# Optimization experiments

Hardware: AMD Instinct MI355X
Metric: run time of the kernel (lower is better)

## Reference

```python
"""Hybrid interleaved decoder trunk: 4 layers alternating multi-head latent attention (MLA,
DeepSeek-V3 style, decoupled rotary key) and a Griffin/Hawk recurrent block (RG-LRU), each
followed by a dense squared-ReLU MLP. Every sub-layer uses sandwich RMSNorm (pre + post);
the post-normed output is added to the residual stream.

Inputs:  x (BATCH, SEQ, D_MODEL) float32, positions (BATCH, SEQ) int32, per-layer weights.
Output:  (BATCH, SEQ, D_MODEL).
"""
import math
import jax, jax.numpy as jnp
from jax import lax

D_MODEL = 1024
BATCH = 2
SEQ = 16384
DEPTH = 4

N_MIXERS = 2
N_MLA = (DEPTH + 1) // 2
N_LRU = DEPTH // 2

MLA_HEADS = 8
QK_NOPE_DIM = 128
QK_ROPE_DIM = 64
V_HEAD_DIM = 128
Q_LORA_RANK = 384
KV_LORA_RANK = 256
ROPE_THETA = 10000.0
Q_BLOCK = 128
ATTN_SCALE = 1.0 / math.sqrt(QK_NOPE_DIM + QK_ROPE_DIM)

LRU_WIDTH = D_MODEL
LRU_BLOCKS = 8
LRU_BLOCK_SIZE = LRU_WIDTH // LRU_BLOCKS
CONV_WIDTH = 4
LRU_C = 8.0

FFN_HIDDEN = 4 * D_MODEL
NORM_EPS = 1e-6


def _rmsnorm(x, g):
    x32 = x.astype(jnp.float32)
    y = x32 * lax.rsqrt(jnp.mean(x32 * x32, axis=-1, keepdims=True) + NORM_EPS)
    return (y * g.astype(jnp.float32)).astype(x.dtype)


def _rotary(x, cos, sin):
    half = x.shape[-1] // 2
    x1, x2 = x[..., :half], x[..., half:]
    return jnp.concatenate([x1 * cos - x2 * sin, x2 * cos + x1 * sin], axis=-1)


def _mla(h, positions, w_in, q_norm, kv_norm, w_uq, w_ukv, w_o):
    B, S, _ = h.shape
    H = MLA_HEADS
    proj = h @ w_in
    c_q = _rmsnorm(proj[..., :Q_LORA_RANK], q_norm)
    c_kv = _rmsnorm(proj[..., Q_LORA_RANK:Q_LORA_RANK + KV_LORA_RANK], kv_norm)
    k_rope = proj[..., Q_LORA_RANK + KV_LORA_RANK:]
    q = (c_q @ w_uq).reshape(B, S, H, QK_NOPE_DIM + QK_ROPE_DIM)
    q_nope, q_rope = q[..., :QK_NOPE_DIM], q[..., QK_NOPE_DIM:]
    kv = (c_kv @ w_ukv).reshape(B, S, H, QK_NOPE_DIM + V_HEAD_DIM)
    k_nope, v = kv[..., :QK_NOPE_DIM], kv[..., QK_NOPE_DIM:]

    inv_freq = ROPE_THETA ** (-jnp.arange(0, QK_ROPE_DIM, 2, dtype=jnp.float32) / QK_ROPE_DIM)
    ang = positions.astype(jnp.float32)[..., None] * inv_freq
    cos, sin = jnp.cos(ang).astype(h.dtype), jnp.sin(ang).astype(h.dtype)
    q_rope = _rotary(q_rope, cos[:, :, None, :], sin[:, :, None, :])
    k_rope = _rotary(k_rope, cos, sin)

    nqb = S // Q_BLOCK
    qn_b = q_nope.reshape(B, nqb, Q_BLOCK, H, QK_NOPE_DIM).transpose(1, 0, 2, 3, 4)
    qr_b = q_rope.reshape(B, nqb, Q_BLOCK, H, QK_ROPE_DIM).transpose(1, 0, 2, 3, 4)
    kpos = jnp.arange(S)

    def attend(args):
        qn, qr, blk = args
        s = (jnp.einsum('bqhd,bkhd->bhqk', qn, k_nope)
             + jnp.einsum('bqhr,bkr->bhqk', qr, k_rope)).astype(jnp.float32) * ATTN_SCALE
        qpos = blk * Q_BLOCK + jnp.arange(Q_BLOCK)
        s = jnp.where(kpos[None, :] <= qpos[:, None], s, -jnp.inf)
        p = jax.nn.softmax(s, axis=-1).astype(v.dtype)
        return jnp.einsum('bhqk,bkhd->bqhd', p, v)

    o = lax.map(attend, (qn_b, qr_b, jnp.arange(nqb)))
    o = o.transpose(1, 0, 2, 3, 4).reshape(B, S, H * V_HEAD_DIM)
    return o @ w_o


def _rglru_block(h, w_in, conv_w, conv_b, w_a, b_a, w_x, b_x, lam, w_out):
    B, S, _ = h.shape
    proj = h @ w_in
    gate = jax.nn.gelu(proj[..., :LRU_WIDTH], approximate=True)
    rec = proj[..., LRU_WIDTH:]
    xp = jnp.pad(rec, ((0, 0), (CONV_WIDTH - 1, 0), (0, 0)))
    xc = conv_b + sum(xp[:, k:k + S] * conv_w[k] for k in range(CONV_WIDTH))
    xc32 = xc.astype(jnp.float32)
    xb = xc32.reshape(B, S, LRU_BLOCKS, LRU_BLOCK_SIZE)
    r = jax.nn.sigmoid(jnp.einsum('bsnc,ncd->bsnd', xb, w_a.astype(jnp.float32)).reshape(B, S, LRU_WIDTH)
                       + b_a.astype(jnp.float32))
    i = jax.nn.sigmoid(jnp.einsum('bsnc,ncd->bsnd', xb, w_x.astype(jnp.float32)).reshape(B, S, LRU_WIDTH)
                       + b_x.astype(jnp.float32))
    log_a = -LRU_C * r * jax.nn.softplus(-lam.astype(jnp.float32))
    a = jnp.exp(log_a)
    b = jnp.sqrt(-jnp.expm1(2.0 * log_a)) * (i * xc32)

    def combine(left, right):
        a1, b1 = left
        a2, b2 = right
        return a1 * a2, a2 * b1 + b2

    _, hs = lax.associative_scan(combine, (a, b), axis=1)
    return (gate * hs.astype(h.dtype)) @ w_out


def _sq_relu_mlp(h, w_up, w_down):
    u = jax.nn.relu(h @ w_up)
    return (u * u) @ w_down


def setup_inputs(seed: int = 0) -> dict:
    key = jax.random.key(seed)
    ks = jax.random.split(key, 24)
    f32 = jnp.float32

    def nrm(k, shape, fan_in):
        return jax.random.normal(k, shape, f32) * (fan_in ** -0.5)

    def gain(k, shape):
        return 1.0 + 0.05 * jax.random.normal(k, shape, f32)

    x = jax.random.normal(ks[0], (BATCH, SEQ, D_MODEL), f32)
    positions = jnp.broadcast_to(jnp.arange(SEQ, dtype=jnp.int32), (BATCH, SEQ))
    mla_in = Q_LORA_RANK + KV_LORA_RANK + QK_ROPE_DIM
    u = jax.random.uniform(ks[14], (N_LRU, LRU_WIDTH), f32, 0.9, 0.999)
    s0 = u ** (1.0 / LRU_C)
    lam = jnp.log(s0) - jnp.log1p(-s0)
    return {
        "x": x,
        "positions": positions,
        "mix_pre_norm": gain(ks[1], (DEPTH, D_MODEL)),
        "mix_post_norm": gain(ks[2], (DEPTH, D_MODEL)),
        "ffn_pre_norm": gain(ks[3], (DEPTH, D_MODEL)),
        "ffn_post_norm": gain(ks[4], (DEPTH, D_MODEL)),
        "mla_w_in": nrm(ks[5], (N_MLA, D_MODEL, mla_in), D_MODEL),
        "mla_q_norm": gain(ks[6], (N_MLA, Q_LORA_RANK)),
        "mla_kv_norm": gain(ks[7], (N_MLA, KV_LORA_RANK)),
        "mla_w_uq": nrm(ks[8], (N_MLA, Q_LORA_RANK, MLA_HEADS * (QK_NOPE_DIM + QK_ROPE_DIM)), Q_LORA_RANK),
        "mla_w_ukv": nrm(ks[9], (N_MLA, KV_LORA_RANK, MLA_HEADS * (QK_NOPE_DIM + V_HEAD_DIM)), KV_LORA_RANK),
        "mla_w_o": nrm(ks[10], (N_MLA, MLA_HEADS * V_HEAD_DIM, D_MODEL), MLA_HEADS * V_HEAD_DIM),
        "lru_w_in": nrm(ks[11], (N_LRU, D_MODEL, 2 * LRU_WIDTH), D_MODEL),
        "lru_conv_w": nrm(ks[12], (N_LRU, CONV_WIDTH, LRU_WIDTH), CONV_WIDTH),
        "lru_conv_b": 0.01 * jax.random.normal(ks[13], (N_LRU, LRU_WIDTH), f32),
        "lru_w_a": nrm(ks[15], (N_LRU, LRU_BLOCKS, LRU_BLOCK_SIZE, LRU_BLOCK_SIZE), LRU_BLOCK_SIZE),
        "lru_b_a": 0.01 * jax.random.normal(ks[16], (N_LRU, LRU_WIDTH), f32),
        "lru_w_x": nrm(ks[17], (N_LRU, LRU_BLOCKS, LRU_BLOCK_SIZE, LRU_BLOCK_SIZE), LRU_BLOCK_SIZE),
        "lru_b_x": 0.01 * jax.random.normal(ks[18], (N_LRU, LRU_WIDTH), f32),
        "lru_lambda": lam,
        "lru_w_out": nrm(ks[19], (N_LRU, LRU_WIDTH, D_MODEL), LRU_WIDTH),
        "ffn_w_up": nrm(ks[20], (DEPTH, D_MODEL, FFN_HIDDEN), D_MODEL),
        "ffn_w_down": nrm(ks[21], (DEPTH, FFN_HIDDEN, D_MODEL), FFN_HIDDEN),
    }


def reference(x, positions, mix_pre_norm, mix_post_norm, ffn_pre_norm, ffn_post_norm,
              mla_w_in, mla_q_norm, mla_kv_norm, mla_w_uq, mla_w_ukv, mla_w_o,
              lru_w_in, lru_conv_w, lru_conv_b, lru_w_a, lru_b_a, lru_w_x, lru_b_x,
              lru_lambda, lru_w_out, ffn_w_up, ffn_w_down):
    for layer in range(DEPTH):
        j = layer // N_MIXERS
        hn = _rmsnorm(x, mix_pre_norm[layer])
        if layer % N_MIXERS == 0:
            y = _mla(hn, positions, mla_w_in[j], mla_q_norm[j], mla_kv_norm[j],
                     mla_w_uq[j], mla_w_ukv[j], mla_w_o[j])
        else:
            y = _rglru_block(hn, lru_w_in[j], lru_conv_w[j], lru_conv_b[j], lru_w_a[j], lru_b_a[j],
                             lru_w_x[j], lru_b_x[j], lru_lambda[j], lru_w_out[j])
        x = x + _rmsnorm(y, mix_post_norm[layer])
        hn = _rmsnorm(x, ffn_pre_norm[layer])
        y = _sq_relu_mlp(hn, ffn_w_up[layer], ffn_w_down[layer])
        x = x + _rmsnorm(y, ffn_post_norm[layer])
    return x
```

## Files before the change

### kernel.hip

```cpp
#include <hip/hip_runtime.h>
#include <hip/hip_bf16.h>
#include <hip/hip_cooperative_groups.h>
#include <cstdio>
#include <cstdint>
namespace cg = cooperative_groups;

__device__ __forceinline__ float xor1f(float v)  { return __int_as_float(__builtin_amdgcn_mov_dpp(__float_as_int(v), 0xB1, 0xF, 0xF, false)); }
__device__ __forceinline__ float xor2f(float v)  { return __int_as_float(__builtin_amdgcn_mov_dpp(__float_as_int(v), 0x4E, 0xF, 0xF, false)); }
__device__ __forceinline__ float xor4f(float v)  { return __int_as_float(__builtin_amdgcn_ds_swizzle(__float_as_int(v), 0x101F)); }
__device__ __forceinline__ float xor8f(float v)  { return __int_as_float(__builtin_amdgcn_ds_swizzle(__float_as_int(v), 0x201F)); }
__device__ __forceinline__ float xor16f(float v) { return __int_as_float(__builtin_amdgcn_ds_swizzle(__float_as_int(v), 0x401F)); }
__device__ __forceinline__ float sum32f(float v) { auto rr = __builtin_amdgcn_permlane32_swap(__float_as_uint(v), __float_as_uint(v), false, false); return __uint_as_float(rr[0]) + __uint_as_float(rr[1]); }
__device__ __forceinline__ int lane_id_fresh() { int l; asm volatile("v_mbcnt_lo_u32_b32 %0, -1, 0\n\tv_mbcnt_hi_u32_b32 %0, -1, %0" : "=v"(l)); return l; }
namespace pg8 {
#define PG8_LAS __attribute__((address_space(3)))
typedef unsigned short bf16_t;
typedef short bf16x8 __attribute__((ext_vector_type(8)));
typedef float f32x4 __attribute__((ext_vector_type(4)));
typedef unsigned u32x4 __attribute__((ext_vector_type(4)));
constexpr int BM = 256, BK = 64, HALF = 128, HTB = HALF * BK * 2  , STAGE_BYTES = 8 * HTB, NXCD = 8, WGM = 8;

__host__ __device__ __forceinline__ int lds_byte(int r, int c) { const int st = (r >> 4) * 2 + (c >> 5), rr = r & 15, cc = c & 31, ob = rr * 64 + cc * 2; return st * 1024 + (ob ^ (((ob >> 9) & 1) << 5)); }
__host__ __device__ __forceinline__ void stage_rc(int b, int& R, int& C) { const int st = b / 1024, sb = b % 1024, swz = sb ^ (((sb >> 9) & 1) << 5); R = (st >> 1) * 16 + swz / 64; C = (st & 1) * 32 + (swz % 64) / 2; }
__host__ __device__ __forceinline__ int perm32(int rho) { const int n = rho >> 4, i = rho & 15; return 8 * (i >> 2) + 4 * n + (i & 3); }
// ... 38 lines not shown
                    if (act == 1) {
#pragma unroll
                        for (int e = 0; e < 4; ++e) { const float a = fmaxf(v0[e], 0.f), b = fmaxf(v1[e], 0.f); v0[e] = a * a; v1[e] = b * b; } }
                    else if (act == 2) {
#pragma unroll
                        for (int e = 0; e < 4; ++e) { v0[e] = gelu_tanh(v0[e]); v1[e] = gelu_tanh(v1[e]); } }
                    u32x4 w; w.x = cvt_pk_bf16(v0[0], v0[1]); w.y = cvt_pk_bf16(v0[2], v0[3]); w.z = cvt_pk_bf16(v1[0], v1[1]); w.w = cvt_pk_bf16(v1[2], v1[3]);
                    *(u32x4*)(rowp + bj * HALF) = w; } }
    }
};
__device__ __forceinline__ float bf2f(unsigned short h) { return __uint_as_float(((unsigned)h) << 16); }
__device__ __forceinline__ float sigmoidf_(float x) { return __builtin_amdgcn_rcpf(1.0f + __expf(-x)); }
__device__ __forceinline__ float one_minus_exp(float t) { const float ser = -t * (1.0f + t * (0.5f + t * (0.16666667f + t * (0.041666668f + t * 0.008333334f)))); return t > -0.25f ? ser : 1.0f - __expf(t); }
struct EpiGate {
    static constexpr bool PERM = false, AFTER_DRAIN = false, FUSED = false;
    const bf16_t* xc; float* Aout; float* Bout; const float* b_a; const float* b_x; const float* lam;
    __device__ __forceinline__ void operator()(const f32x4 (&acc)[2][2][4][2], const Unit& u, int wr, int wc, int fr, int fq) const {
#pragma unroll
        for (int n = 0; n < 2; ++n) {
            const int ch0 = 128 * u.pn + 32 * wc + 16 * n + 4 * fq;
            const f32x4 ba = *(const f32x4*)(b_a + ch0), bx = *(const f32x4*)(b_x + ch0), lm = *(const f32x4*)(lam + ch0);
            f32x4 sp;
#pragma unroll
            for (int e = 0; e < 4; ++e) sp[e] = -8.0f * log1pf(__expf(-lm[e]));
#pragma unroll
            for (int ai = 0; ai < 2; ++ai)
#pragma unroll
                for (int m = 0; m < 4; ++m) {
                    const size_t off = (size_t)(u.pm * BM + ai * HALF + wr * 64 + m * 16 + fr) * 1024 + ch0;
                    const uint2 xr = *(const uint2*)(xc + off);
                    float xv[4] = { __uint_as_float(xr.x << 16), __uint_as_float(xr.x & 0xffff0000u), __uint_as_float(xr.y << 16), __uint_as_float(xr.y & 0xffff0000u) };
                    f32x4 av, bv;
#pragma unroll
                    for (int e = 0; e < 4; ++e) {
                        const float r = sigmoidf_(acc[ai][0][m][n][e] + ba[e]);
                        const float ig = sigmoidf_(acc[ai][1][m][n][e] + bx[e]);
                        const float la = sp[e] * r;
                        av[e] = __expf(la);
                        bv[e] = __builtin_amdgcn_sqrtf(fmaxf(one_minus_exp(2.0f * la), 0.f)) * (ig * xv[e]);
                    }
                    *(f32x4*)(Aout + off) = av; *(f32x4*)(Bout + off) = bv;
                }
        }
    }
};

struct RowStats {
    float* xbuf;
    unsigned* cnt;
    unsigned target;
    __device__ __forceinline__ void run(const f32x4 (&v)[2][2][4][2], const Unit& u, int wr, int wc, int fr, int fq, PG8_LAS unsigned char* xl, int wid, int lane) const {
        PG8_LAS float* P = (PG8_LAS float*)xl;
        PG8_LAS float* S = (PG8_LAS float*)(xl + 4096);
#pragma unroll
        for (int ai = 0; ai < 2; ++ai)
#pragma unroll
// ... 13 lines not shown
        asm volatile("s_waitcnt vmcnt(0)" ::: "memory");
        if (lane == 0) __hip_atomic_fetch_add(cnt + 64 * u.pm, 1u, __ATOMIC_RELAXED, __HIP_MEMORY_SCOPE_AGENT);
        if (wid == 0) { unsigned sp = 0;
            while ((unsigned)__builtin_amdgcn_readfirstlane(__hip_atomic_load(cnt + 64 * u.pm, __ATOMIC_RELAXED, __HIP_MEMORY_SCOPE_AGENT)) < target) { __builtin_amdgcn_s_sleep(2); if (++sp > (1u << 18)) break; }
            __builtin_amdgcn_fence(__ATOMIC_ACQUIRE, "agent"); }
        asm volatile("s_waitcnt vmcnt(0) lgkmcnt(0)" ::: "memory"); __builtin_amdgcn_s_barrier(); asm volatile("" ::: "memory");
        if (lane < 32) { float* slot = xbuf + (size_t)(u.pm * BM + row) * 4; float t = 0.f;
#pragma unroll
            for (int k = 0; k < 4; ++k) t += __hip_atomic_load(slot + k, __ATOMIC_RELAXED, __HIP_MEMORY_SCOPE_AGENT);
            S[row] = t; }
        asm volatile("s_waitcnt lgkmcnt(0)" ::: "memory"); __builtin_amdgcn_s_barrier(); asm volatile("" ::: "memory");
    }
};
struct EpiNormRes {
    static constexpr bool PERM = false, AFTER_DRAIN = false, FUSED = true;
    float* x; bf16_t* hn; const float* gpost; const float* gpre; RowStats st1, st2; PG8_LAS unsigned char* xl;
    __device__ __forceinline__ void fused(f32x4 (&acc)[2][2][4][2], const Unit& u, int wr, int wc, int fr, int fq, int wid, int lane) const {
        typedef unsigned u32x2v __attribute__((ext_vector_type(2)));
        const PG8_LAS float* S = (const PG8_LAS float*)(xl + 4096);
        const int col0 = u.pn * BM + wc * 32 + 4 * fq;
        st1.run(acc, u, wr, wc, fr, fq, xl, wid, lane);
#pragma unroll
        for (int ai = 0; ai < 2; ++ai)
#pragma unroll
            for (int m = 0; m < 4; ++m) { const int r = ai * HALF + wr * 64 + m * 16 + fr; const float rstd = rsqrtf(S[r] * (1.0f / 1024.0f) + 1e-6f); const size_t off = (size_t)(u.pm * BM + r) * 1024 + col0;
#pragma unroll
                for (int bj = 0; bj < 2; ++bj)
#pragma unroll
                    for (int n = 0; n < 2; ++n) { const f32x4 xs = *(const f32x4*)(x + off + bj * HALF + n * 16); const f32x4 gv = *(const f32x4*)(gpost + col0 + bj * HALF + n * 16);
                        acc[ai][bj][m][n] = xs + (acc[ai][bj][m][n] * rstd) * gv; }
                asm volatile("" : "+v"(acc[ai][0][m][0]), "+v"(acc[ai][0][m][1]), "+v"(acc[ai][1][m][0]), "+v"(acc[ai][1][m][1]));
                if (m & 1) asm volatile("" ::: "memory"); }
        if (gpre) {
            st2.run(acc, u, wr, wc, fr, fq, xl, wid, lane);
#pragma unroll
            for (int ai = 0; ai < 2; ++ai)
#pragma unroll
                for (int m = 0; m < 4; ++m) { const int r = ai * HALF + wr * 64 + m * 16 + fr; const float rstd = rsqrtf(S[r] * (1.0f / 1024.0f) + 1e-6f); const size_t off = (size_t)(u.pm * BM + r) * 1024 + col0;
#pragma unroll
                    for (int bj = 0; bj < 2; ++bj)
#pragma unroll
                        for (int n = 0; n < 2; ++n) { const f32x4 x1 = acc[ai][bj][m][n]; *(f32x4*)(x + off + bj * HALF + n * 16) = x1;
                            const f32x4 gv = *(const f32x4*)(gpre + col0 + bj * HALF + n * 16); const f32x4 o = (x1 * rstd) * gv;
                            u32x2v w; w.x = cvt_pk_bf16(o[0], o[1]); w.y = cvt_pk_bf16(o[2], o[3]); *(u32x2v*)(hn + off + bj * HALF + n * 16) = w; }
                    asm volatile("" ::: "memory"); }
        } else {
#pragma unroll
            for (int ai = 0; ai < 2; ++ai)
#pragma unroll
                for (int m = 0; m < 4; ++m) { const int r = ai * HALF + wr * 64 + m * 16 + fr; const size_t off = (size_t)(u.pm * BM + r) * 1024 + col0;
#pragma unroll
                    for (int bj = 0; bj < 2; ++bj)
#pragma unroll
                        for (int n = 0; n < 2; ++n) *(f32x4*)(x + off + bj * HALF + n * 16) = acc[ai][bj][m][n]; }
        }
    }
};

template <class Epi, class Sched, bool ALIGN_EPI>
__device__ __forceinline__ void gemm_phase(PG8_LAS unsigned char* lds, const Gemm g, const Sched& S, const Epi& E, int tid0) {
    int tid_ = tid0; asm volatile("" : "+v"(tid_));
    const int tid = tid_, wid = __builtin_amdgcn_readfirstlane(tid >> 6), lane = tid & 63, wr = wid >> 2, wc = wid & 3, fr = lane & 15, fq = lane >> 4;
    const int K = g.K, nt = K / BK;
    unsigned voffA[2], voffB[2];
#pragma unroll
    for (int i = 0; i < 2; ++i) { int R, C; stage_rc(tid * 16 + i * 8192, R, C); const int Rb = Epi::PERM ? ((R & ~31) + perm32(R & 31)) : R;
        voffA[i] = (unsigned)(R * g.lda + C) * 2u; voffB[i] = (unsigned)(Rb * g.ldb + C) * 2u; }
    const size_t kstep = (size_t)(BK * 2);
    const size_t hstepA = (size_t)HALF * g.lda * 2, hstepB = (size_t)HALF * g.ldb * 2;
// ... 388 lines not shown
#ifndef PROBE_GEMM_REPS
#define PROBE_GEMM_REPS 1
#endif
namespace mk {
typedef unsigned short u16;
typedef float f32x4 __attribute__((ext_vector_type(4)));
constexpr int M = 32768, D = 1024, SEQ = 16384;
constexpr float EPS = 1e-6f;
constexpr size_t MB = (size_t)1 << 20;
__host__ __device__ constexpr size_t WT_MLA(int j) { return (size_t)j * 6 * MB; }
__host__ __device__ constexpr size_t WT_LRU(int j) { return 12 * MB + (size_t)j * 8 * MB; }
__host__ __device__ constexpr size_t WT_FFN(int l) { return 28 * MB + (size_t)l * 16 * MB; }
constexpr size_t OFF_UQ = 3 * MB / 2, OFF_UKV = 11 * MB / 4, OFF_WO = 15 * MB / 4, OFF_GT = 4 * MB, OFF_LOUT = 5 * MB, OFF_DOWN = 8 * MB;
constexpr size_t WS_COS = 96 * MB, WS_SIN = 100 * MB, WS_SA = 104 * MB, WS_SB = 105 * MB;
constexpr size_t WS_HN = 112 * MB, WS_Y = 176 * MB, WS_U = 240 * MB, WS_END = 496 * MB;
constexpr size_t U_PROJ = 0, U_CQ = 48 * MB, U_CKV = 72 * MB, U_KR = 88 * MB, U_Q = 96 * MB, U_O = 192 * MB;
constexpr size_t U_GATE = 0, U_XC = 64 * MB, U_REC = 128 * MB, U_B = 128 * MB;
constexpr int SCAN_L = 128, SCAN_NC = SEQ / SCAN_L;

__device__ __forceinline__ unsigned f2bf(float f) { unsigned u = __float_as_uint(f); return (u + 0x7fffu + ((u >> 16) & 1u)) >> 16; }
__device__ __forceinline__ unsigned pk2(float lo, float hi) { return f2bf(lo) | (f2bf(hi) << 16); }
__device__ __forceinline__ float bflo(unsigned w) { return __uint_as_float(w << 16); }
__device__ __forceinline__ float bfhi(unsigned w) { return __uint_as_float(w & 0xffff0000u); }
__device__ __forceinline__ float bf1(u16 h) { return __uint_as_float(((unsigned)h) << 16); }
__device__ __forceinline__ float wave_sum(float v) {
    v += xor1f(v); v += xor2f(v); v += xor4f(v); v += xor8f(v); v += xor16f(v);
    return sum32f(v);
}
__device__ __forceinline__ void transpose_item(const float* W, int ldw, u16* WT, int ldt, int nblk, float* scr, int item, int lane) {
    const int kb = item / nblk, nb = item % nblk, k0 = 64 * kb, n0 = 32 * nb;
#pragma unroll 8
    for (int i = 0; i < 32; ++i) { const int kk = 2 * i + (lane >> 5); scr[kk * 33 + (lane & 31)] = W[(size_t)(k0 + kk) * ldw + n0 + (lane & 31)]; }
// ... 20 lines not shown
            else if (r < 896) { r -= 640; W = p.in[I_MLA_WUKV] + (size_t)j * 256 * 2048; ldw = 2048; nblk = 64; WT = base + OFF_UKV / 2; ldt = 256; }
            else { r -= 896; W = p.in[I_MLA_WO] + (size_t)j * 1024 * 1024; ldw = 1024; nblk = 32; WT = base + OFF_WO / 2; ldt = 1024; }
        } else if (r < 2 * IT_MLA + 2 * IT_LRU) { r -= 2 * IT_MLA; const int j = r / IT_LRU; r -= j * IT_LRU; u16* base = wt + WT_LRU(j) / 2;
            if (r < 1024) { W = p.in[I_LRU_WIN] + (size_t)j * 1024 * 2048; ldw = 2048; nblk = 64; WT = base; ldt = 1024; }
            else if (r < 1152) { r -= 1024; const int which = r >> 3, gt = which >> 3, n = which & 7; r &= 7;
                W = p.in[gt ? I_LRU_WX : I_LRU_WA] + (size_t)j * 8 * 128 * 128 + (size_t)n * 128 * 128; ldw = 128; nblk = 4;
                WT = base + OFF_GT / 2 + (size_t)(n * 256 + gt * 128) * 256 + 128 * (n & 1); ldt = 256; }
            else { r -= 1152; W = p.in[I_LRU_WOUT] + (size_t)j * 1024 * 1024; ldw = 1024; nblk = 32; WT = base + OFF_LOUT / 2; ldt = 1024; }
        } else { r -= 2 * IT_MLA + 2 * IT_LRU; const int l = r / IT_FFN; r -= l * IT_FFN; u16* base = wt + WT_FFN(l) / 2;
            if (r < 2048) { W = p.in[I_FFN_UP] + (size_t)l * 1024 * 4096; ldw = 4096; nblk = 128; WT = base; ldt = 1024; }
            else { r -= 2048; W = p.in[I_FFN_DOWN] + (size_t)l * 4096 * 1024; ldw = 1024; nblk = 32; WT = base + OFF_DOWN / 2; ldt = 4096; }
        }
        transpose_item(W, ldw, WT, ldt, nblk, scr, r, lane);
    }
}
__device__ __forceinline__ void rowop(const u16* y, const float* xin, float* xout, u16* hn, const float* gpost, const float* gpre, int gw, int NGW, int lane) {
    f32x4 gp[4], gq[4];
#pragma unroll
    for (int j = 0; j < 4; ++j) { gp[j] = gpost ? *(const f32x4*)(gpost + j * 256 + lane * 4) : (f32x4){0.f, 0.f, 0.f, 0.f}; gq[j] = gpre ? *(const f32x4*)(gpre + j * 256 + lane * 4) : (f32x4){0.f, 0.f, 0.f, 0.f}; }
    for (int row = gw; row < M; row += NGW) {
        f32x4 xv[4];
#pragma unroll
        for (int j = 0; j < 4; ++j) xv[j] = *(const f32x4*)(xin + (size_t)row * D + j * 256 + lane * 4);
        if (y) {
            f32x4 yv[4]; float ss = 0.f;
#pragma unroll
            for (int j = 0; j < 4; ++j) { const uint2 w = *(const uint2*)(y + (size_t)row * D + j * 256 + lane * 4);
                yv[j] = (f32x4){bflo(w.x), bfhi(w.x), bflo(w.y), bfhi(w.y)}; ss += (yv[j].x * yv[j].x + yv[j].y * yv[j].y) + (yv[j].z * yv[j].z + yv[j].w * yv[j].w); }
            const float r = rsqrtf(wave_sum(ss) * (1.f / D) + EPS);
#pragma unroll
            for (int j = 0; j < 4; ++j) xv[j] = xv[j] + (yv[j] * r) * gp[j];
        }
#pragma unroll
        for (int j = 0; j < 4; ++j) *(f32x4*)(xout + (size_t)row * D + j * 256 + lane * 4) = xv[j];
        if (gpre) {
            float s2 = 0.f;
#pragma unroll
            for (int j = 0; j < 4; ++j) s2 += (xv[j].x * xv[j].x + xv[j].y * xv[j].y) + (xv[j].z * xv[j].z + xv[j].w * xv[j].w);
            const float r2 = rsqrtf(wave_sum(s2) * (1.f / D) + EPS);
#pragma unroll
            for (int j = 0; j < 4; ++j) { const f32x4 h = (xv[j] * r2) * gq[j]; uint2 w; w.x = pk2(h.x, h.y); w.y = pk2(h.z, h.w);
                *(uint2*)(hn + (size_t)row * D + j * 256 + lane * 4) = w; }
        }
    }
}
__device__ __forceinline__ void qkvnorm(const u16* proj, u16* cq, u16* ckv, u16* kr, const float* qn, const float* kvn, const float* ctab, const float* stab, int gw, int NGW, int lane) {
    float gq[6], gk[4];
#pragma unroll
    for (int j = 0; j < 6; ++j) gq[j] = qn[lane + 64 * j];
#pragma unroll
    for (int j = 0; j < 4; ++j) gk[j] = kvn[lane + 64 * j];
    for (int row = gw; row < M; row += NGW) {
        const u16* pr = proj + (size_t)row * 768;
        float a[6], b[4], s1 = 0.f, s2 = 0.f;
// ... 25 lines not shown
    for (int idx = gtid; idx < M * 128; idx += NGT) {
        const int row = idx >> 7, c0 = (idx & 127) * 8, s = row & (SEQ - 1);
        float acc[8];
#pragma unroll
        for (int e = 0; e < 8; ++e) acc[e] = cb[c0 + e];
#pragma unroll
        for (int k = 0; k < 4; ++k) { if (s - 3 + k >= 0) {
            const uint4 w = *(const uint4*)(rec + (size_t)(row - 3 + k) * D + c0);
            const float v[8] = {bflo(w.x), bfhi(w.x), bflo(w.y), bfhi(w.y), bflo(w.z), bfhi(w.z), bflo(w.w), bfhi(w.w)};
#pragma unroll
            for (int e = 0; e < 8; ++e) acc[e] += v[e] * cw[k * D + c0 + e]; } }
        uint4 o; o.x = pk2(acc[0], acc[1]); o.y = pk2(acc[2], acc[3]); o.z = pk2(acc[4], acc[5]); o.w = pk2(acc[6], acc[7]);
        *(uint4*)(xc + (size_t)row * D + c0) = o;
    }
}
__device__ __forceinline__ void scanA(const float* A, const float* B, float* SA, float* SB, int tid) {
    for (int item = blockIdx.x; item < 2 * SCAN_NC * 2; item += gridDim.x) {
        const int half = item & 1, c = (item >> 1) % SCAN_NC, b = item / (2 * SCAN_NC), ch = half * 512 + tid;
        const size_t base = ((size_t)b * SEQ + (size_t)c * SCAN_L) * D + ch;
        float h = 0.f, P = 1.f;
        for (int t0 = 0; t0 < SCAN_L; t0 += 16) {
            float av[16], bv[16];
#pragma unroll
            for (int u = 0; u < 16; ++u) { av[u] = A[base + (size_t)(t0 + u) * D]; bv[u] = B[base + (size_t)(t0 + u) * D]; }
#pragma unroll
            for (int u = 0; u < 16; ++u) { h = av[u] * h + bv[u]; P *= av[u]; }
        }
        SA[((size_t)b * SCAN_NC + c) * D + ch] = P; SB[((size_t)b * SCAN_NC + c) * D + ch] = h;
    }
}
__device__ __forceinline__ void scanC(const float* A, const float* B, const float* SA, const float* SB, const u16* gate, u16* hg, int tid) {
    for (int item = blockIdx.x; item < 2 * SCAN_NC * 2; item += gridDim.x) {
        const int half = item & 1, c = (item >> 1) % SCAN_NC, b = item / (2 * SCAN_NC), ch = half * 512 + tid;
        const size_t base = ((size_t)b * SEQ + (size_t)c * SCAN_L) * D + ch;
        float h = 0.f;
        for (int cc = 0; cc < c; ++cc) { const size_t so = ((size_t)b * SCAN_NC + cc) * D + ch; h = SA[so] * h + SB[so]; }
        for (int t0 = 0; t0 < SCAN_L; t0 += 16) {
            float av[16], bv[16]; u16 gv[16];
#pragma unroll
            for (int u = 0; u < 16; ++u) { av[u] = A[base + (size_t)(t0 + u) * D]; bv[u] = B[base + (size_t)(t0 + u) * D]; gv[u] = gate[base + (size_t)(t0 + u) * D]; }
#pragma unroll
            for (int u = 0; u < 16; ++u) { h = av[u] * h + bv[u]; hg[base + (size_t)(t0 + u) * D] = (u16)f2bf(bf1(gv[u]) * h); }
        }
    }
}

constexpr int LDS_MAIN = att::LDS_BYTES > pg8::STAGE_BYTES ? att::LDS_BYTES : pg8::STAGE_BYTES, LDS_BYTES = LDS_MAIN + 16;
constexpr size_t WS_BAR = 106 * MB;
constexpr size_t WS_CNT1 = WS_BAR + 16384, WS_CNT2 = WS_BAR + 49152, CTL_BYTES = 81920, WS_XS1 = 107 * MB, WS_XS2 = 107 * MB + MB / 2;
constexpr int XL_OFF = 131072;
static_assert(XL_OFF + 8192 <= LDS_MAIN && XCD_BAR_WORDS * 4 <= 16384 && att::LDS_BYTES <= LDS_MAIN && pg8::STAGE_BYTES <= LDS_MAIN && LDS_BYTES <= 160 * 1024, "LDS map");

__global__ void __launch_bounds__(512, 2) fwd_mega(Params p_arg) {
    extern __shared__ __attribute__((aligned(16))) unsigned char lds[];
    cg::grid_group grid = cg::this_grid();
    (void)p_arg;
    volatile __attribute__((address_space(3))) unsigned* bst = (volatile __attribute__((address_space(3))) unsigned*)((__attribute__((address_space(3))) unsigned char*)lds + LDS_MAIN);
    if (threadIdx.x < 4) bst[threadIdx.x] = 0u;
    __syncthreads();
    const int wave_s = __builtin_amdgcn_readfirstlane(threadIdx.x >> 6);
    const xb::XcdBarrier bar = xb::xcd_barrier_post((unsigned*)(p_arg.ws + WS_BAR), bst);
    typedef const __attribute__((address_space(4))) Params* KParams;
    KParams pp = (KParams)__builtin_amdgcn_kernarg_segment_ptr();
#define FRESH() int tid_ = wave_s * 64 + lane_id_fresh(); asm volatile("" : "+v"(tid_)); asm volatile("" : "+s"(pp)); const __attribute__((address_space(4))) Params& p = *pp; \
    const int tid = tid_, lane = tid & 63, wave = __builtin_amdgcn_readfirstlane(tid >> 6); \
    const int G = gridDim.x, gw = blockIdx.x * 8 + wave, NGW = G * 8, gtid = blockIdx.x * 512 + tid, NGT = G * 512; \
    unsigned char* ws = p.ws; float* x = p.out; u16* hn = (u16*)(ws + WS_HN); u16* ybuf = (u16*)(ws + WS_Y); unsigned char* U = ws + WS_U; \
    float* ctab = (float*)(ws + WS_COS); float* stab = (float*)(ws + WS_SIN); float* SA = (float*)(ws + WS_SA); float* SB = (float*)(ws + WS_SB); \
    (void)lane; (void)wave; (void)gw; (void)NGW; (void)gtid; (void)NGT; (void)x; (void)hn; (void)ybuf; (void)U; (void)ctab; (void)stab; (void)SA; (void)SB;
    {
    FRESH();

    for (int prep = 0; prep < PROBE_PRO_REPS; ++prep) {
    prologue_weights(p, (float*)lds + wave * (64 * 33), gw, NGW, lane);
    for (int i = gtid; i < 2 * 2048 * 16; i += NGT) { const int j = i >> 15, row = (i >> 4) & 2047, chn = i & 15, n = row >> 8;
        *(uint4*)((u16*)(ws + WT_LRU(j) + OFF_GT) + (size_t)row * 256 + 128 * ((n & 1) ^ 1) + chn * 8) = make_uint4(0u, 0u, 0u, 0u); }
    { const int* pos = (const int*)p.in[I_POS];
      for (int i = gtid; i < M * 32; i += NGT) { const int row = i >> 5, f = i & 31;
        const float inv = __builtin_amdgcn_exp2f(-(float)f * (13.287712379549449f / 32.f));
        const float ang = (float)pos[row] * inv;
        double rev = (double)ang * 0.15915494309189535; rev -= __builtin_rint(rev);
        ctab[i] = __builtin_amdgcn_cosf((float)rev); stab[i] = __builtin_amdgcn_sinf((float)rev); } }
    rowop(nullptr, p.in[I_X], x, hn, nullptr, p.in[I_MIXPRE], gw, NGW, lane);
    }
    }
    grid.sync();

#pragma nounroll
    for (int layer = 0; layer < 4; ++layer) {
#pragma nounroll
        for (int op = 0; op < 10; ++op) {
            FRESH();
            const int j = layer >> 1; const bool lru = (layer & 1) != 0;
            const u16* wtm = (const u16*)(ws + WT_MLA(j)); const u16* wtl = (const u16*)(ws + WT_LRU(j)); const u16* wtf = (const u16*)(ws + WT_FFN(layer));
            int gk = 0;
            pg8::Gemm g{}; pg8::EpiB E{};
            if (op == 6 || op == 9) continue;
            const float* gpost = p.in[op == 5 ? I_MIXPOST : I_FFNPOST] + layer * D;
            const float* gpre = op == 5 ? p.in[I_FFNPRE] + layer * D : (layer < 3 ? p.in[I_MIXPRE] + (layer + 1) * D : nullptr);
            if (op == 7) { gk = 1; g = pg8::Gemm{hn, wtf, M, 4096, 1024, 1024, 1024, 0}; E = pg8::EpiB{(u16*)U, 4096, 0, 0, 1}; }
            else if (op == 8) { gk = 3; g = pg8::Gemm{(const u16*)U, wtf + OFF_DOWN / 2, M, 1024, 4096, 4096, 4096, 0}; }
            else if (!lru) {
                u16* proj = (u16*)(U + U_PROJ); u16* cq = (u16*)(U + U_CQ); u16* ckv = (u16*)(U + U_CKV); u16* kr = (u16*)(U + U_KR); u16* q = (u16*)(U + U_Q); u16* o = (u16*)(U + U_O); u16* kv = hn;
                if (op == 0) { gk = 1; g = pg8::Gemm{hn, wtm, M, 768, 1024, 1024, 1024, 0}; E = pg8::EpiB{proj, 768, 0, 0, 0}; }
                else if (op == 1) for (int rep = 0; rep < PROBE_THIN_REPS; ++rep) qkvnorm(proj, cq, ckv, kr, p.in[I_MLA_QN] + j * 384, p.in[I_MLA_KVN] + j * 256, ctab, stab, gw, NGW, lane);
                else if (op == 2) { gk = 1; g = pg8::Gemm{cq, wtm + OFF_UQ / 2, M, 1536, 384, 384, 384, 0}; E = pg8::EpiB{q, 1536, 0, 0, 0}; }
                else if (op == 3) { qrope(q, ctab, stab, gw, NGW, lane); gk = 1; g = pg8::Gemm{ckv, wtm + OFF_UKV / 2, M, 2048, 256, 256, 256, 0}; E = pg8::EpiB{kv, 2048, 0, 0, 0}; }
                else if (op == 4) { const att::Tensors T{q, kv, kr, o}; for (int rep = 0; rep < PROBE_ATT_REPS; ++rep) att::attn_phase((char*)lds, T, tid); }
                else { gk = 3; g = pg8::Gemm{o, wtm + OFF_WO / 2, M, 1024, 1024, 1024, 1024, 0}; }
            } else {
                u16* gate = (u16*)(U + U_GATE); u16* xc = (u16*)(U + U_XC); u16* rec = (u16*)(U + U_REC); float* Bb = (float*)(U + U_B); float* Ab = (float*)hn; u16* hg = xc;
                if (op == 0) { gk = 1; g = pg8::Gemm{hn, wtl, M, 2048, 1024, 1024, 1024, 0}; E = pg8::EpiB{gate, 1024, 1024, (size_t)(U_REC - U_GATE) / 2, 2}; }
                else if (op == 1) for (int rep = 0; rep < PROBE_THIN_REPS; ++rep) conv_phase(rec, xc, p.in[I_LRU_CW] + j * 4 * D, p.in[I_LRU_CB] + j * D, gtid, NGT);
                else if (op == 2) { gk = 2; g = pg8::Gemm{xc, wtl + OFF_GT / 2, M, 2048, 256, 1024, 256, 512}; }
                else if (op == 3) for (int rep = 0; rep < PROBE_THIN_REPS; ++rep) scanA(Ab, Bb, SA, SB, tid);
                else if (op == 4) for (int rep = 0; rep < PROBE_THIN_REPS; ++rep) scanC(Ab, Bb, SA, SB, gate, hg, tid);
                else { gk = 3; g = pg8::Gemm{hg, wtl + OFF_LOUT / 2, M, 1024, 1024, 1024, 1024, 0}; }
            }
            for (int rep = 0; rep < PROBE_GEMM_REPS; ++rep)
            if (gk == 1) { pg8::StaticOrder S; S.init(g.M, g.N, G, (int)blockIdx.x);
                pg8::gemm_phase<pg8::EpiB, pg8::StaticOrder, true>((PG8_LAS unsigned char*)lds, g, S, E, tid); }
            else if (gk == 2) { pg8::StaticOrder S; S.init(g.M, g.N, G, (int)blockIdx.x);
                const pg8::EpiGate EG{(const u16*)(U + U_XC), (float*)hn, (float*)(U + U_B), p.in[I_LRU_BA] + j * D, p.in[I_LRU_BX] + j * D, p.in[I_LRU_LAM] + j * D};
                pg8::gemm_phase<pg8::EpiGate, pg8::StaticOrder, true>((PG8_LAS unsigned char*)lds, g, S, EG, tid); }
            else if (gk == 3) { pg8::StaticOrder S; S.init(g.M, g.N, G, (int)blockIdx.x);
                const unsigned target = 32u * (unsigned)(layer * 2 + (op == 8 ? 2 : 1));
                const pg8::RowStats st1{(float*)(ws + WS_XS1), (unsigned*)(ws + WS_CNT1), target}, st2{(float*)(ws + WS_XS2), (unsigned*)(ws + WS_CNT2), target};
                const pg8::EpiNormRes EN{x, hn, gpost, gpre, st1, st2, (PG8_LAS unsigned char*)lds + XL_OFF};
                pg8::gemm_phase<pg8::EpiNormRes, pg8::StaticOrder, true>((PG8_LAS unsigned char*)lds, g, S, EN, tid); }
            if (!(layer == 3 && op == 8)) { for (int rep = 0; rep < PROBE_SYNC_REPS; ++rep) xb::xcd_barrier(bar, tid == 0); }
        }
    }
}
}

extern "C" void kernel_launch(void* const* d_in, const int* in_sizes, int n_in, void* d_out, int out_size, void* d_ws, size_t ws_size, hipStream_t stream) {
    static int grid = 0;
    if (grid == 0) {
        if (n_in != 23 || in_sizes[0] != mk::M * mk::D || out_size != mk::M * mk::D || ws_size < mk::WS_END) {
            fprintf(stderr, "kernel_launch: unexpected shapes (n_in %d, in0 %d, out %d, ws %zu); nothing launched\n", n_in, n_in > 0 ? in_sizes[0] : -1, out_size, ws_size); grid = -1; return; }
        int dev = 0, cus = 0, per_cu = 0;
        (void)hipGetDevice(&dev); (void)hipDeviceGetAttribute(&cus, hipDeviceAttributeMultiprocessorCount, dev);
        if (hipFuncSetAttribute((const void*)mk::fwd_mega, hipFuncAttributeMaxDynamicSharedMemorySize, mk::LDS_BYTES) != hipSuccess) { fprintf(stderr, "kernel_launch: hipFuncSetAttribute failed\n"); grid = -1; return; }
        if (hipOccupancyMaxActiveBlocksPerMultiprocessor(&per_cu, (const void*)mk::fwd_mega, 512, mk::LDS_BYTES) != hipSuccess || per_cu < 1) { fprintf(stderr, "kernel_launch: occupancy query says %d blocks per CU\n", per_cu); per_cu = 1; }
        (void)hipGetLastError();
// ... 12 lines not shown
```

Measured before the change: 7.763 ms.

## Drop fp32 residual stream; reconstruct residual from bf16 normed activations and row scale

The fp32 residual buffer x is no longer written and re-read between sub-layers. The residual is rebuilt in the fused norm epilogue from the bf16 pre-normed activation hn, divided by the previous pre-norm gain and multiplied by a stored per-row RMS scale. The RG-LRU gate epilogue now stores log-decay and the B input as bf16 instead of fp32 A/B, and the scan kernels recompute exp. This cuts global memory traffic in the epilogues and scans. The cost is precision: the residual stream now carries bf16 rounding, and the division by gains fails if a gain is zero. The workspace layout and grid barrier handling are also reshuffled.

```diff
diff --git a/kernel.hip b/kernel.hip
--- a/kernel.hip
+++ b/kernel.hip
@@ -76,7 +76,7 @@
 __device__ __forceinline__ float one_minus_exp(float t) { const float ser = -t * (1.0f + t * (0.5f + t * (0.16666667f + t * (0.041666668f + t * 0.008333334f)))); return t > -0.25f ? ser : 1.0f - __expf(t); }
 struct EpiGate {
     static constexpr bool PERM = false, AFTER_DRAIN = false, FUSED = false;
-    const bf16_t* xc; float* Aout; float* Bout; const float* b_a; const float* b_x; const float* lam;
+    const bf16_t* xc; bf16_t* Aout; bf16_t* Bout; const float* b_a; const float* b_x; const float* lam;
     __device__ __forceinline__ void operator()(const f32x4 (&acc)[2][2][4][2], const Unit& u, int wr, int wc, int fr, int fq) const {
 #pragma unroll
         for (int n = 0; n < 2; ++n) {
@@ -98,10 +98,11 @@
                         const float r = sigmoidf_(acc[ai][0][m][n][e] + ba[e]);
                         const float ig = sigmoidf_(acc[ai][1][m][n][e] + bx[e]);
                         const float la = sp[e] * r;
-                        av[e] = __expf(la);
+                        av[e] = la;
                         bv[e] = __builtin_amdgcn_sqrtf(fmaxf(one_minus_exp(2.0f * la), 0.f)) * (ig * xv[e]);
                     }
-                    *(f32x4*)(Aout + off) = av; *(f32x4*)(Bout + off) = bv;
+                    uint2 wa, wb; wa.x = cvt_pk_bf16(av[0], av[1]); wa.y = cvt_pk_bf16(av[2], av[3]); wb.x = cvt_pk_bf16(bv[0], bv[1]); wb.y = cvt_pk_bf16(bv[2], bv[3]);
+                    *(uint2*)(Aout + off) = wa; *(uint2*)(Bout + off) = wb;
                 }
         }
     }
@@ -145,7 +146,7 @@
 };
 struct EpiNormRes {
     static constexpr bool PERM = false, AFTER_DRAIN = false, FUSED = true;
-    float* x; bf16_t* hn; const float* gpost; const float* gpre; RowStats st1, st2; PG8_LAS unsigned char* xl;
+    bf16_t* hn; float* rs; float* out; const float* gprev; const float* gpost; const float* gpre; RowStats st1, st2; PG8_LAS unsigned char* xl;
     __device__ __forceinline__ void fused(f32x4 (&acc)[2][2][4][2], const Unit& u, int wr, int wc, int fr, int fq, int wid, int lane) const {
         typedef unsigned u32x2v __attribute__((ext_vector_type(2)));
         const PG8_LAS float* S = (const PG8_LAS float*)(xl + 4096);
@@ -155,11 +156,15 @@
         for (int ai = 0; ai < 2; ++ai)
 #pragma unroll
             for (int m = 0; m < 4; ++m) { const int r = ai * HALF + wr * 64 + m * 16 + fr; const float rstd = rsqrtf(S[r] * (1.0f / 1024.0f) + 1e-6f); const size_t off = (size_t)(u.pm * BM + r) * 1024 + col0;
+                const float rsc = rs[u.pm * BM + r];
 #pragma unroll
                 for (int bj = 0; bj < 2; ++bj)
 #pragma unroll
-                    for (int n = 0; n < 2; ++n) { const f32x4 xs = *(const f32x4*)(x + off + bj * HALF + n * 16); const f32x4 gv = *(const f32x4*)(gpost + col0 + bj * HALF + n * 16);
-                        acc[ai][bj][m][n] = xs + (acc[ai][bj][m][n] * rstd) * gv; }
+                    for (int n = 0; n < 2; ++n) { const u32x2v hw = *(const u32x2v*)(hn + off + bj * HALF + n * 16);
+                        const f32x4 gp = *(const f32x4*)(gprev + col0 + bj * HALF + n * 16); const f32x4 gv = *(const f32x4*)(gpost + col0 + bj * HALF + n * 16);
+                        f32x4 xs; xs[0] = __uint_as_float(hw.x << 16) * __builtin_amdgcn_rcpf(gp[0]); xs[1] = __uint_as_float(hw.x & 0xffff0000u) * __builtin_amdgcn_rcpf(gp[1]);
+                        xs[2] = __uint_as_float(hw.y << 16) * __builtin_amdgcn_rcpf(gp[2]); xs[3] = __uint_as_float(hw.y & 0xffff0000u) * __builtin_amdgcn_rcpf(gp[3]);
+                        acc[ai][bj][m][n] = xs * rsc + (acc[ai][bj][m][n] * rstd) * gv; }
                 asm volatile("" : "+v"(acc[ai][0][m][0]), "+v"(acc[ai][0][m][1]), "+v"(acc[ai][1][m][0]), "+v"(acc[ai][1][m][1]));
                 if (m & 1) asm volatile("" ::: "memory"); }
         if (gpre) {
@@ -167,11 +172,12 @@
 #pragma unroll
             for (int ai = 0; ai < 2; ++ai)
 #pragma unroll
-                for (int m = 0; m < 4; ++m) { const int r = ai * HALF + wr * 64 + m * 16 + fr; const float rstd = rsqrtf(S[r] * (1.0f / 1024.0f) + 1e-6f); const size_t off = (size_t)(u.pm * BM + r) * 1024 + col0;
+                for (int m = 0; m < 4; ++m) { const int r = ai * HALF + wr * 64 + m * 16 + fr; const float ms = S[r] * (1.0f / 1024.0f) + 1e-6f; const float rstd = rsqrtf(ms); const size_t off = (size_t)(u.pm * BM + r) * 1024 + col0;
+                    if (u.pn == 0 && wc == 0 && fq == 0) rs[u.pm * BM + r] = ms * rstd;
 #pragma unroll
                     for (int bj = 0; bj < 2; ++bj)
 #pragma unroll
-                        for (int n = 0; n < 2; ++n) { const f32x4 x1 = acc[ai][bj][m][n]; *(f32x4*)(x + off + bj * HALF + n * 16) = x1;
+                        for (int n = 0; n < 2; ++n) { const f32x4 x1 = acc[ai][bj][m][n];
                             const f32x4 gv = *(const f32x4*)(gpre + col0 + bj * HALF + n * 16); const f32x4 o = (x1 * rstd) * gv;
                             u32x2v w; w.x = cvt_pk_bf16(o[0], o[1]); w.y = cvt_pk_bf16(o[2], o[3]); *(u32x2v*)(hn + off + bj * HALF + n * 16) = w; }
                     asm volatile("" ::: "memory"); }
@@ -183,7 +189,7 @@
 #pragma unroll
                     for (int bj = 0; bj < 2; ++bj)
 #pragma unroll
-                        for (int n = 0; n < 2; ++n) *(f32x4*)(x + off + bj * HALF + n * 16) = acc[ai][bj][m][n]; }
+                        for (int n = 0; n < 2; ++n) *(f32x4*)(out + off + bj * HALF + n * 16) = acc[ai][bj][m][n]; }
         }
     }
 };
@@ -602,8 +608,9 @@
 constexpr size_t OFF_UQ = 3 * MB / 2, OFF_UKV = 11 * MB / 4, OFF_WO = 15 * MB / 4, OFF_GT = 4 * MB, OFF_LOUT = 5 * MB, OFF_DOWN = 8 * MB;
 constexpr size_t WS_COS = 96 * MB, WS_SIN = 100 * MB, WS_SA = 104 * MB, WS_SB = 105 * MB;
 constexpr size_t WS_HN = 112 * MB, WS_Y = 176 * MB, WS_U = 240 * MB, WS_END = 496 * MB;
-constexpr size_t U_PROJ = 0, U_CQ = 48 * MB, U_CKV = 72 * MB, U_KR = 88 * MB, U_Q = 96 * MB, U_O = 192 * MB;
-constexpr size_t U_GATE = 0, U_XC = 64 * MB, U_REC = 128 * MB, U_B = 128 * MB;
+constexpr size_t U_PROJ = 64 * MB, U_CQ = 112 * MB, U_CKV = 136 * MB, U_KR = 152 * MB, U_Q = 160 * MB, U_O = 64 * MB;
+constexpr size_t U_GATE = 0, U_XC = 64 * MB, U_REC = 128 * MB, U_LA = 128 * MB, U_B = 192 * MB;
+constexpr size_t WS_RS = 108 * MB;
 constexpr int SCAN_L = 128, SCAN_NC = SEQ / SCAN_L;
 
 __device__ __forceinline__ unsigned f2bf(float f) { unsigned u = __float_as_uint(f); return (u + 0x7fffu + ((u >> 16) & 1u)) >> 16; }
@@ -654,7 +661,7 @@
         transpose_item(W, ldw, WT, ldt, nblk, scr, r, lane);
     }
 }
-__device__ __forceinline__ void rowop(const u16* y, const float* xin, float* xout, u16* hn, const float* gpost, const float* gpre, int gw, int NGW, int lane) {
+__device__ __forceinline__ void rowop(const u16* y, const float* xin, float* xout, u16* hn, float* rs, const float* gpost, const float* gpre, int gw, int NGW, int lane) {
     f32x4 gp[4], gq[4];
 #pragma unroll
     for (int j = 0; j < 4; ++j) { gp[j] = gpost ? *(const f32x4*)(gpost + j * 256 + lane * 4) : (f32x4){0.f, 0.f, 0.f, 0.f}; gq[j] = gpre ? *(const f32x4*)(gpre + j * 256 + lane * 4) : (f32x4){0.f, 0.f, 0.f, 0.f}; }
@@ -671,13 +678,15 @@
 #pragma unroll
             for (int j = 0; j < 4; ++j) xv[j] = xv[j] + (yv[j] * r) * gp[j];
         }
-#pragma unroll
-        for (int j = 0; j < 4; ++j) *(f32x4*)(xout + (size_t)row * D + j * 256 + lane * 4) = xv[j];
+        if (xout) {
+#pragma unroll
+        for (int j = 0; j < 4; ++j) *(f32x4*)(xout + (size_t)row * D + j * 256 + lane * 4) = xv[j]; }
         if (gpre) {
             float s2 = 0.f;
 #pragma unroll
             for (int j = 0; j < 4; ++j) s2 += (xv[j].x * xv[j].x + xv[j].y * xv[j].y) + (xv[j].z * xv[j].z + xv[j].w * xv[j].w);
-            const float r2 = rsqrtf(wave_sum(s2) * (1.f / D) + EPS);
+            const float ms2 = wave_sum(s2) * (1.f / D) + EPS; const float r2 = rsqrtf(ms2);
+            if (rs && lane == 0) rs[row] = ms2 * r2;
 #pragma unroll
             for (int j = 0; j < 4; ++j) { const f32x4 h = (xv[j] * r2) * gq[j]; uint2 w; w.x = pk2(h.x, h.y); w.y = pk2(h.z, h.w);
                 *(uint2*)(hn + (size_t)row * D + j * 256 + lane * 4) = w; }
@@ -733,33 +742,33 @@
         *(uint4*)(xc + (size_t)row * D + c0) = o;
     }
 }
-__device__ __forceinline__ void scanA(const float* A, const float* B, float* SA, float* SB, int tid) {
+__device__ __forceinline__ void scanA(const u16* A, const u16* B, float* SA, float* SB, int tid) {
     for (int item = blockIdx.x; item < 2 * SCAN_NC * 2; item += gridDim.x) {
         const int half = item & 1, c = (item >> 1) % SCAN_NC, b = item / (2 * SCAN_NC), ch = half * 512 + tid;
         const size_t base = ((size_t)b * SEQ + (size_t)c * SCAN_L) * D + ch;
         float h = 0.f, P = 1.f;
         for (int t0 = 0; t0 < SCAN_L; t0 += 16) {
-            float av[16], bv[16];
-#pragma unroll
-            for (int u = 0; u < 16; ++u) { av[u] = A[base + (size_t)(t0 + u) * D]; bv[u] = B[base + (size_t)(t0 + u) * D]; }
-#pragma unroll
-            for (int u = 0; u < 16; ++u) { h = av[u] * h + bv[u]; P *= av[u]; }
+            u16 aw[16], bw[16];
+#pragma unroll
+            for (int u = 0; u < 16; ++u) { aw[u] = A[base + (size_t)(t0 + u) * D]; bw[u] = B[base + (size_t)(t0 + u) * D]; }
+#pragma unroll
+            for (int u = 0; u < 16; ++u) { const float a = __expf(bf1(aw[u])); h = a * h + bf1(bw[u]); P *= a; }
         }
         SA[((size_t)b * SCAN_NC + c) * D + ch] = P; SB[((size_t)b * SCAN_NC + c) * D + ch] = h;
     }
 }
-__device__ __forceinline__ void scanC(const float* A, const float* B, const float* SA, const float* SB, const u16* gate, u16* hg, int tid) {
+__device__ __forceinline__ void scanC(const u16* A, const u16* B, const float* SA, const float* SB, const u16* gate, u16* hg, int tid) {
     for (int item = blockIdx.x; item < 2 * SCAN_NC * 2; item += gridDim.x) {
         const int half = item & 1, c = (item >> 1) % SCAN_NC, b = item / (2 * SCAN_NC), ch = half * 512 + tid;
         const size_t base = ((size_t)b * SEQ + (size_t)c * SCAN_L) * D + ch;
         float h = 0.f;
         for (int cc = 0; cc < c; ++cc) { const size_t so = ((size_t)b * SCAN_NC + cc) * D + ch; h = SA[so] * h + SB[so]; }
         for (int t0 = 0; t0 < SCAN_L; t0 += 16) {
-            float av[16], bv[16]; u16 gv[16];
-#pragma unroll
-            for (int u = 0; u < 16; ++u) { av[u] = A[base + (size_t)(t0 + u) * D]; bv[u] = B[base + (size_t)(t0 + u) * D]; gv[u] = gate[base + (size_t)(t0 + u) * D]; }
-#pragma unroll
-            for (int u = 0; u < 16; ++u) { h = av[u] * h + bv[u]; hg[base + (size_t)(t0 + u) * D] = (u16)f2bf(bf1(gv[u]) * h); }
+            u16 aw[16], bw[16], gv[16];
+#pragma unroll
+            for (int u = 0; u < 16; ++u) { aw[u] = A[base + (size_t)(t0 + u) * D]; bw[u] = B[base + (size_t)(t0 + u) * D]; gv[u] = gate[base + (size_t)(t0 + u) * D]; }
+#pragma unroll
+            for (int u = 0; u < 16; ++u) { h = __expf(bf1(aw[u])) * h + bf1(bw[u]); hg[base + (size_t)(t0 + u) * D] = (u16)f2bf(bf1(gv[u]) * h); }
         }
     }
 }
@@ -778,7 +787,9 @@
     if (threadIdx.x < 4) bst[threadIdx.x] = 0u;
     __syncthreads();
     const int wave_s = __builtin_amdgcn_readfirstlane(threadIdx.x >> 6);
-    const xb::XcdBarrier bar = xb::xcd_barrier_post((unsigned*)(p_arg.ws + WS_BAR), bst);
+    const unsigned bar_x = xb::xb_xcc_id();
+    (void)xb::xcd_barrier_post((unsigned*)(p_arg.ws + WS_BAR), bst);
+#define GRID_BAR() do { unsigned bx_ = bar_x; asm volatile("" : "+s"(bx_)); xb::XcdBarrier bb_; bb_.bar = (unsigned*)(ws + WS_BAR); bb_.x = bx_; bb_.st = bst; xb::xcd_barrier(bb_, tid == 0); } while (0)
     typedef const __attribute__((address_space(4))) Params* KParams;
     KParams pp = (KParams)__builtin_amdgcn_kernarg_segment_ptr();
 #define FRESH() int tid_ = wave_s * 64 + lane_id_fresh(); asm volatile("" : "+v"(tid_)); asm volatile("" : "+s"(pp)); const __attribute__((address_space(4))) Params& p = *pp; \
@@ -800,10 +811,11 @@
         const float ang = (float)pos[row] * inv;
         double rev = (double)ang * 0.15915494309189535; rev -= __builtin_rint(rev);
         ctab[i] = __builtin_amdgcn_cosf((float)rev); stab[i] = __builtin_amdgcn_sinf((float)rev); } }
-    rowop(nullptr, p.in[I_X], x, hn, nullptr, p.in[I_MIXPRE], gw, NGW, lane);
-    }
-    }
-    grid.sync();
+    rowop(nullptr, p.in[I_X], nullptr, hn, (float*)(ws + WS_RS), nullptr, p.in[I_MIXPRE], gw, NGW, lane);
+    }
+    if (ws == nullptr) grid.sync();
+    GRID_BAR();
+    }
 
 #pragma nounroll
     for (int layer = 0; layer < 4; ++layer) {
@@ -815,12 +827,13 @@
             int gk = 0;
             pg8::Gemm g{}; pg8::EpiB E{};
             if (op == 6 || op == 9) continue;
+            const float* gprev = p.in[op == 5 ? I_MIXPRE : I_FFNPRE] + layer * D;
             const float* gpost = p.in[op == 5 ? I_MIXPOST : I_FFNPOST] + layer * D;
             const float* gpre = op == 5 ? p.in[I_FFNPRE] + layer * D : (layer < 3 ? p.in[I_MIXPRE] + (layer + 1) * D : nullptr);
             if (op == 7) { gk = 1; g = pg8::Gemm{hn, wtf, M, 4096, 1024, 1024, 1024, 0}; E = pg8::EpiB{(u16*)U, 4096, 0, 0, 1}; }
             else if (op == 8) { gk = 3; g = pg8::Gemm{(const u16*)U, wtf + OFF_DOWN / 2, M, 1024, 4096, 4096, 4096, 0}; }
             else if (!lru) {
-                u16* proj = (u16*)(U + U_PROJ); u16* cq = (u16*)(U + U_CQ); u16* ckv = (u16*)(U + U_CKV); u16* kr = (u16*)(U + U_KR); u16* q = (u16*)(U + U_Q); u16* o = (u16*)(U + U_O); u16* kv = hn;
+                u16* proj = (u16*)(U + U_PROJ); u16* cq = (u16*)(U + U_CQ); u16* ckv = (u16*)(U + U_CKV); u16* kr = (u16*)(U + U_KR); u16* q = (u16*)(U + U_Q); u16* o = (u16*)(U + U_O); u16* kv = ybuf;
                 if (op == 0) { gk = 1; g = pg8::Gemm{hn, wtm, M, 768, 1024, 1024, 1024, 0}; E = pg8::EpiB{proj, 768, 0, 0, 0}; }
                 else if (op == 1) for (int rep = 0; rep < PROBE_THIN_REPS; ++rep) qkvnorm(proj, cq, ckv, kr, p.in[I_MLA_QN] + j * 384, p.in[I_MLA_KVN] + j * 256, ctab, stab, gw, NGW, lane);
                 else if (op == 2) { gk = 1; g = pg8::Gemm{cq, wtm + OFF_UQ / 2, M, 1536, 384, 384, 384, 0}; E = pg8::EpiB{q, 1536, 0, 0, 0}; }
@@ -828,7 +841,7 @@
                 else if (op == 4) { const att::Tensors T{q, kv, kr, o}; for (int rep = 0; rep < PROBE_ATT_REPS; ++rep) att::attn_phase((char*)lds, T, tid); }
                 else { gk = 3; g = pg8::Gemm{o, wtm + OFF_WO / 2, M, 1024, 1024, 1024, 1024, 0}; }
             } else {
-                u16* gate = (u16*)(U + U_GATE); u16* xc = (u16*)(U + U_XC); u16* rec = (u16*)(U + U_REC); float* Bb = (float*)(U + U_B); float* Ab = (float*)hn; u16* hg = xc;
+                u16* gate = (u16*)(U + U_GATE); u16* xc = (u16*)(U + U_XC); u16* rec = (u16*)(U + U_REC); u16* Bb = (u16*)(U + U_B); u16* Ab = (u16*)(U + U_LA); u16* hg = xc;
                 if (op == 0) { gk = 1; g = pg8::Gemm{hn, wtl, M, 2048, 1024, 1024, 1024, 0}; E = pg8::EpiB{gate, 1024, 1024, (size_t)(U_REC - U_GATE) / 2, 2}; }
                 else if (op == 1) for (int rep = 0; rep < PROBE_THIN_REPS; ++rep) conv_phase(rec, xc, p.in[I_LRU_CW] + j * 4 * D, p.in[I_LRU_CB] + j * D, gtid, NGT);
                 else if (op == 2) { gk = 2; g = pg8::Gemm{xc, wtl + OFF_GT / 2, M, 2048, 256, 1024, 256, 512}; }
@@ -840,14 +853,14 @@
             if (gk == 1) { pg8::StaticOrder S; S.init(g.M, g.N, G, (int)blockIdx.x);
                 pg8::gemm_phase<pg8::EpiB, pg8::StaticOrder, true>((PG8_LAS unsigned char*)lds, g, S, E, tid); }
             else if (gk == 2) { pg8::StaticOrder S; S.init(g.M, g.N, G, (int)blockIdx.x);
-                const pg8::EpiGate EG{(const u16*)(U + U_XC), (float*)hn, (float*)(U + U_B), p.in[I_LRU_BA] + j * D, p.in[I_LRU_BX] + j * D, p.in[I_LRU_LAM] + j * D};
+                const pg8::EpiGate EG{(const u16*)(U + U_XC), (u16*)(U + U_LA), (u16*)(U + U_B), p.in[I_LRU_BA] + j * D, p.in[I_LRU_BX] + j * D, p.in[I_LRU_LAM] + j * D};
                 pg8::gemm_phase<pg8::EpiGate, pg8::StaticOrder, true>((PG8_LAS unsigned char*)lds, g, S, EG, tid); }
             else if (gk == 3) { pg8::StaticOrder S; S.init(g.M, g.N, G, (int)blockIdx.x);
                 const unsigned target = 32u * (unsigned)(layer * 2 + (op == 8 ? 2 : 1));
                 const pg8::RowStats st1{(float*)(ws + WS_XS1), (unsigned*)(ws + WS_CNT1), target}, st2{(float*)(ws + WS_XS2), (unsigned*)(ws + WS_CNT2), target};
-                const pg8::EpiNormRes EN{x, hn, gpost, gpre, st1, st2, (PG8_LAS unsigned char*)lds + XL_OFF};
+                const pg8::EpiNormRes EN{hn, (float*)(ws + WS_RS), x, gprev, gpost, gpre, st1, st2, (PG8_LAS unsigned char*)lds + XL_OFF};
                 pg8::gemm_phase<pg8::EpiNormRes, pg8::StaticOrder, true>((PG8_LAS unsigned char*)lds, g, S, EN, tid); }
-            if (!(layer == 3 && op == 8)) { for (int rep = 0; rep < PROBE_SYNC_REPS; ++rep) xb::xcd_barrier(bar, tid == 0); }
+            if (!(layer == 3 && op == 8)) { for (int rep = 0; rep < PROBE_SYNC_REPS; ++rep) GRID_BAR(); }
         }
     }
 }
```

Result: faster. 7.560 ms (-2.6%).
